# Optimization experiments

Measured on AMD Instinct MI355X. Metric: run time of the kernel, lower is better.

The kernel has to match this reference:

```python
import math
import jax, jax.numpy as jnp
from jax import lax
import numpy as np


D_MODEL = 1024
BATCH = 2
SEQ = 8192
DEPTH = 2

N_META = 16
CHUNK = 128
PAD = CHUNK
ROPE_THETA = 10000.0
EPS = 1e-6
LB_FLOOR = 1e-30
RET_HEADS = 4
RET_DK = 128
RET_DV = 256
HG_HEADS = 8
HG_DK = 128
HG_DV = 128
DA_HEADS = 8
DA_DH = 64
DA_DV = 2 * DA_DH
N_BRANCH = 3
BRANCH_WIDTH = 1024
D_FF = 2816
CONV_W = 3
Q_BLOCK = 128
MASK_VALUE = -1e30
RET_QK_W = RET_HEADS * RET_DK
RET_V_W = RET_HEADS * RET_DV
HG_K_W = HG_HEADS * HG_DK
HG_V_W = HG_HEADS * HG_DV
DA_QK_W = DA_HEADS * 2 * DA_DH
DA_V_W = DA_HEADS * DA_DV
IN_SPLITS = (RET_QK_W, RET_QK_W, RET_V_W, RET_V_W, HG_K_W, HG_K_W, HG_V_W, HG_V_W, DA_QK_W, DA_QK_W, DA_V_W, N_BRANCH * D_MODEL)
IN_WIDTH = sum(IN_SPLITS)
F32 = jnp.float32


def _rms(x):
    xf = x.astype(F32)
    return xf * lax.rsqrt(jnp.mean(xf * xf, axis=-1, keepdims=True) + EPS)


def rms_norm(x, g):
    return (_rms(x) * g.astype(F32)).astype(x.dtype)


def rope(x, pos):
    d = x.shape[-1]
    inv = ROPE_THETA ** (-jnp.arange(0, d, 2, dtype=F32) / d)
    ang = pos.astype(F32)[:, None] * inv[None, :]
    cos = jnp.cos(ang)[None, :, None, :]
    sin = jnp.sin(ang)[None, :, None, :]
    x1, x2 = jnp.split(x, 2, axis=-1)
    return jnp.concatenate([x1 * cos - x2 * sin, x2 * cos + x1 * sin], axis=-1)


def to_chunks(x):
    b, l = x.shape[:2]
    return jnp.swapaxes(x.reshape((b, l // CHUNK, CHUNK) + x.shape[2:]), 0, 1)


def from_chunks(x):
    n, b = x.shape[:2]
    return jnp.swapaxes(x, 0, 1).reshape((b, n * CHUNK) + x.shape[3:])


def retention(q, k, v, gate, valid, pos):
    b = q.shape[0]
    q = rope(q, pos)
    k = jnp.where(valid[None, :, None, None], rope(k, pos) * RET_DK ** -0.5, 0.0)
    log_g = jnp.log1p(-jnp.exp2(-5.0 - jnp.arange(RET_HEADS, dtype=F32)))
    idx = jnp.arange(CHUNK, dtype=F32)
    gap = idx[:, None] - idx[None, :]
    intra = jnp.where(gap >= 0, jnp.exp(log_g[:, None, None] * jnp.maximum(gap, 0.0)), 0.0)
    q_dec = jnp.exp(log_g[:, None] * (idx[None, :] + 1.0))
    k_dec = jnp.exp(log_g[:, None] * (CHUNK - 1.0 - idx[None, :]))
    c_dec = jnp.exp(log_g * CHUNK)[None, :, None, None]

    def step(state, xs):
        qc, kc, vc = xs
        s = jnp.einsum('bqhd,bkhd->bhqk', qc, kc) * intra[None]
        o = jnp.einsum('bhqk,bkhe->bqhe', s, vc) + jnp.einsum('bqhd,hq,bhde->bqhe', qc, q_dec, state)
        state = c_dec * state + jnp.einsum('bkhd,hk,bkhe->bhde', kc, k_dec, vc)
        return state, o

    s0 = jnp.zeros((b, RET_HEADS, RET_DK, RET_DV), F32)
    _, o = lax.scan(step, s0, (to_chunks(q), to_chunks(k), to_chunks(v)))
    o = _rms(from_chunks(o)) * jax.nn.silu(gate)
    return o.reshape(b, -1, RET_V_W)


def hgrn2(q, f_logit, inp, gate, lb, valid):
    b = q.shape[0]
    lbh = lb.reshape(HG_HEADS, HG_DK)
    log_f = jnp.logaddexp(jnp.log(jnp.maximum(lbh, LB_FLOOR)), jnp.log1p(-lbh) + jax.nn.log_sigmoid(f_logit))
    k = (1.0 - lbh) * jax.nn.sigmoid(-f_logit)
    v = jnp.where(valid[None, :, None, None], inp, 0.0)
    causal = jnp.tril(jnp.ones((CHUNK, CHUNK), bool))[None, :, :, None, None]

    def step(state, xs):
        qc, kc, vc, lfc = xs
        cb = jnp.cumsum(lfc, axis=1)
        rel = cb[:, :, None] - cb[:, None, :]
        dec = jnp.where(causal, jnp.exp(jnp.where(causal, rel, 0.0)), 0.0)
        a = jnp.einsum('bqhd,bkhd,bqkhd->bhqk', qc, kc, dec)
        o = jnp.einsum('bhqk,bkhe->bqhe', a, vc) + jnp.einsum('bqhd,bhde->bqhe', qc * jnp.exp(cb), state)
        c_end = cb[:, -1]
        state = jnp.exp(c_end)[..., None] * state + jnp.einsum('bkhd,bkhe->bhde', kc * jnp.exp(c_end[:, None] - cb), vc)
        return state, o

    s0 = jnp.zeros((b, HG_HEADS, HG_DK, HG_DV), F32)
    _, o = lax.scan(step, s0, (to_chunks(q), to_chunks(k), to_chunks(v), to_chunks(log_f)))
    o = _rms(from_chunks(o)) * jax.nn.silu(gate)
    return o.reshape(b, -1, HG_V_W)


def diff_attention(q, k, v, lam_p, subln_g, lambda_init, valid, pos):
    b, l = q.shape[:2]
    lp = lam_p.astype(F32)
    lam = jnp.exp(jnp.sum(lp[0] * lp[1])) - jnp.exp(jnp.sum(lp[2] * lp[3])) + lambda_init
    q = rope(q.reshape(b, l, 2 * DA_HEADS, DA_DH), pos).reshape(b, l, DA_HEADS, 2, DA_DH) * DA_DH ** -0.5
    k = rope(k.reshape(b, l, 2 * DA_HEADS, DA_DH), pos).reshape(b, l, DA_HEADS, 2, DA_DH)
    n_blk = l // Q_BLOCK
    q_blocks = jnp.swapaxes(q.reshape(b, n_blk, Q_BLOCK, DA_HEADS, 2, DA_DH), 0, 1)
    key_pos = jnp.arange(l)

    def block(args):
        qb, bi = args
        s = jnp.einsum('bqhmd,bkhmd->bhmqk', qb, k)
        q_pos = bi * Q_BLOCK + jnp.arange(Q_BLOCK)
        allowed = (key_pos[None, :] <= q_pos[:, None]) & valid[None, :]
        p = jax.nn.softmax(jnp.where(allowed, s, MASK_VALUE), axis=-1)
        w = p[:, :, 0] - lam * p[:, :, 1]
        return jnp.einsum('bhqk,bkhe->bqhe', w, v)

    o = lax.map(block, (q_blocks, jnp.arange(n_blk)))
    o = jnp.swapaxes(o, 0, 1).reshape(b, l, DA_HEADS, DA_DV)
    o = _rms(o) * subln_g.astype(F32) * (1.0 - lambda_init)
    return o.reshape(b, l, DA_V_W)


def mixer(hn, w_in, w_branch, w_out, lb, lam_p, subln_g, lambda_init, valid, pos):
    b, l, _ = hn.shape
    proj = (hn @ w_in).astype(F32)
    offs = [int(o) for o in np.cumsum(IN_SPLITS)[:-1]]
    rq, rk, rv, rg, hq, hf, hi, hg, dq, dk, dv, mg = jnp.split(proj, offs, axis=-1)
    o_ret = retention(rq.reshape(b, l, RET_HEADS, RET_DK), rk.reshape(b, l, RET_HEADS, RET_DK),
                      rv.reshape(b, l, RET_HEADS, RET_DV), rg.reshape(b, l, RET_HEADS, RET_DV), valid, pos)
    o_hg = hgrn2(hq.reshape(b, l, HG_HEADS, HG_DK), hf.reshape(b, l, HG_HEADS, HG_DK),
                 hi.reshape(b, l, HG_HEADS, HG_DV), hg.reshape(b, l, HG_HEADS, HG_DV), lb, valid)
    o_da = diff_attention(dq.reshape(b, l, DA_HEADS, 2, DA_DH), dk.reshape(b, l, DA_HEADS, 2, DA_DH),
                          dv.reshape(b, l, DA_HEADS, DA_DV), lam_p, subln_g, lambda_init, valid, pos)
    branches = jnp.stack([o_ret, o_hg, o_da], axis=2)
    y_b = jnp.einsum('blnc,ncd->blnd', branches, w_branch.astype(F32))
    gates = jax.nn.sigmoid(mg.reshape(b, l, N_BRANCH, D_MODEL))
    y = jnp.sum(gates * y_b, axis=2)
    return y.astype(hn.dtype) @ w_out


def conv_ffn(hn, w_ffn_in, conv_w, conv_b, w_ffn_out, valid):
    l = hn.shape[1]
    u = jnp.where(valid[None, :, None], hn @ w_ffn_in, 0.0)
    up = jnp.pad(u, ((0, 0), (CONV_W - 1, 0), (0, 0)))
    c = conv_b + sum(conv_w[j] * up[:, j:j + l] for j in range(CONV_W))
    gate, val = jnp.split(c, 2, axis=-1)
    return (jax.nn.silu(gate) * val) @ w_ffn_out


def setup_inputs(seed: int = 0) -> dict:
    key = jax.random.key(seed)
    ks = jax.random.split(key, 16)

    def nrm(k, shape, scale):
        return jax.random.normal(k, shape, F32) * scale

    return {
        'x': nrm(ks[0], (BATCH, SEQ, D_MODEL), 1.0),
        'meta': nrm(ks[1], (N_META, D_MODEL), 1.0),
        'norm_mix_g': 1.0 + nrm(ks[2], (DEPTH, D_MODEL), 0.02),
        'w_in': nrm(ks[3], (DEPTH, D_MODEL, IN_WIDTH), D_MODEL ** -0.5),
        'w_branch': nrm(ks[4], (DEPTH, N_BRANCH, BRANCH_WIDTH, D_MODEL), BRANCH_WIDTH ** -0.5),
        'w_out': nrm(ks[5], (DEPTH, D_MODEL, D_MODEL), D_MODEL ** -0.5),
        'hg_lb': nrm(ks[6], (DEPTH, HG_K_W), 0.1),
        'da_lambda': nrm(ks[7], (DEPTH, 4, DA_DH), 0.1),
        'da_subln_g': 1.0 + nrm(ks[8], (DEPTH, DA_DV), 0.02),
        'norm_ffn_g': 1.0 + nrm(ks[9], (DEPTH, D_MODEL), 0.02),
        'w_ffn_in': nrm(ks[10], (DEPTH, D_MODEL, 2 * D_FF), D_MODEL ** -0.5),
        'ffn_conv_w': nrm(ks[11], (DEPTH, CONV_W, 2 * D_FF), CONV_W ** -0.5),
        'ffn_conv_b': nrm(ks[12], (DEPTH, 2 * D_FF), 0.01),
        'w_ffn_out': nrm(ks[13], (DEPTH, D_FF, D_MODEL), D_FF ** -0.5),
        'norm_final_g': 1.0 + nrm(ks[14], (D_MODEL,), 0.02),
    }


def reference(x, meta, norm_mix_g, w_in, w_branch, w_out, hg_lb, da_lambda, da_subln_g,
              norm_ffn_g, w_ffn_in, ffn_conv_w, ffn_conv_b, w_ffn_out, norm_final_g):
    b, s, d = x.shape
    l = PAD + s
    h = jnp.concatenate([jnp.zeros((b, PAD - N_META, d), x.dtype),
                         jnp.broadcast_to(meta[None].astype(x.dtype), (b, N_META, d)), x], axis=1)
    t = jnp.arange(l)
    valid = t >= PAD - N_META
    pos = t - (PAD - N_META)
    lb_soft = jax.nn.softmax(hg_lb.astype(F32), axis=0)
    lbs = jnp.cumsum(lb_soft, axis=0) - lb_soft[0]
    for li in range(DEPTH):
        lambda_init = 0.8 - 0.6 * math.exp(-0.3 * li)
        h = h + mixer(rms_norm(h, norm_mix_g[li]), w_in[li], w_branch[li], w_out[li], lbs[li],
                      da_lambda[li], da_subln_g[li], lambda_init, valid, pos)
        h = h + conv_ffn(rms_norm(h, norm_ffn_g[li]), w_ffn_in[li], ffn_conv_w[li], ffn_conv_b[li],
                         w_ffn_out[li], valid)
    h = rms_norm(h, norm_final_g)
    return h[:, PAD:]
```

## Files before the change

### kernel.hip

```cpp
#include <hip/hip_runtime.h>
#include <hip/hip_cooperative_groups.h>
#include <cstdio>
#include <cstdint>
namespace cg = cooperative_groups;

typedef unsigned short bf16_t;
typedef __attribute__((ext_vector_type(8))) short bf16x8;
typedef __attribute__((ext_vector_type(4))) short bf16x4;
typedef __attribute__((ext_vector_type(4))) float f32x4;
typedef __attribute__((ext_vector_type(4))) unsigned u32x4;

#define DEV __device__ __forceinline__
#define MFMA(a, b, c) __builtin_amdgcn_mfma_f32_16x16x32_bf16(a, b, c, 0, 0, 0)

constexpr int LT = 8320;
constexpr int NCH = 65;
constexpr int NTHR = 512;
constexpr int LDS_BYTES = 144 * 1024;
constexpr int INW = 13312;
constexpr int DFF = 2816;

constexpr size_t SZ_ACT = (size_t)LT * 1024 * 2;
constexpr size_t OFF_WIN = 0;
constexpr size_t OFF_WB = OFF_WIN + (size_t)INW * 1024 * 2;
constexpr size_t OFF_WO = OFF_WB + (size_t)3 * 1024 * 1024 * 2;
constexpr size_t OFF_WFI = OFF_WO + (size_t)1024 * 1024 * 2;
constexpr size_t OFF_WFO = OFF_WFI + (size_t)5632 * 1024 * 2;
constexpr size_t OFF_H = OFF_WFO + (size_t)1024 * 2816 * 2;
constexpr size_t OFF_HN = OFF_H + (size_t)2 * 128 * 1024 * 4;
constexpr size_t OFF_R128 = OFF_HN + SZ_ACT;
constexpr size_t OFF_R64 = OFF_R128 + (size_t)LT * 64 * 8;
constexpr size_t OFF_CTR = OFF_R64 + (size_t)LT * 32 * 8;
constexpr size_t OFF_ARENA = OFF_CTR + 256;
constexpr size_t OFF_RQ = OFF_ARENA;
constexpr size_t OFF_RK = OFF_RQ + SZ_ACT / 2;
constexpr size_t OFF_RKT = OFF_RK + SZ_ACT / 2;
constexpr size_t OFF_RVT = OFF_RKT + SZ_ACT / 2;
constexpr size_t OFF_HQ = OFF_RVT + SZ_ACT;
constexpr size_t OFF_HK = OFF_HQ + SZ_ACT;
constexpr size_t OFF_HCB = OFF_HK + SZ_ACT;
constexpr size_t OFF_HKET = OFF_HCB + 2 * SZ_ACT;
constexpr size_t OFF_HVT = OFF_HKET + SZ_ACT;
constexpr size_t OFF_DQ = OFF_HVT + SZ_ACT;
constexpr size_t OFF_DK = OFF_DQ + SZ_ACT;
constexpr size_t OFF_DVT = OFF_DK + SZ_ACT;
constexpr size_t OFF_ORET = OFF_DVT + SZ_ACT;
constexpr size_t OFF_OHG = OFF_ORET + SZ_ACT;
constexpr size_t OFF_STR = OFF_OHG + SZ_ACT;
constexpr size_t OFF_STH = OFF_STR + SZ_ACT;
constexpr size_t OFF_HDEC = OFF_STH + SZ_ACT;
constexpr size_t OFF_END = OFF_HDEC + (size_t)65 * 1024 * 4;
constexpr size_t OFF_G = OFF_RQ;
constexpr size_t OFF_Y = OFF_HK;
constexpr size_t OFF_ODA = OFF_HKET;
constexpr size_t OFF_U = OFF_ARENA;
constexpr size_t OFF_GF = OFF_U + (size_t)LT * 5632 * 2;

struct Params {
  const float* in[15];
  float* out;
  unsigned char* ws;
};

DEV int get_tid() { int t = threadIdx.x; asm volatile("" : "+v"(t)); return t; }
DEV int get_bid() { int b = blockIdx.x; asm volatile("" : "+s"(b)); return b; }
DEV float* hrow(const Params& p, int b, int t) {
  return (t < 128) ? (float*)(p.ws + OFF_H) + (size_t)(b * 128 + t) * 1024 : p.out + ((size_t)b * 8192 + (t - 128)) * 1024;
}
typedef __bf16 hwbf16x2 __attribute__((ext_vector_type(2)));
typedef float hwf32x2 __attribute__((ext_vector_type(2)));
DEV unsigned pack2(float a, float b) {
  hwf32x2 f = {a, b};
  hwbf16x2 h = __builtin_convertvector(f, hwbf16x2);
  return __builtin_bit_cast(unsigned, h);
}
DEV bf16_t f2bf(float f) { return (bf16_t)(pack2(f, f) & 0xffffu); }
DEV float bf2f(bf16_t h) { return __uint_as_float(((unsigned)h) << 16); }
DEV uint2 pack4(f32x4 v) { uint2 r; r.x = pack2(v[0], v[1]); r.y = pack2(v[2], v[3]); return r; }
DEV float silu_f(float x) { return x / (1.f + __expf(-x)); }
DEV float sigmoid_f(float x) { return 1.f / (1.f + __expf(-x)); }
DEV float ex2(float x) { return __builtin_amdgcn_exp2f(x); }
DEV bf16x8 ldfrag(const bf16_t* base, int stride, int row, int k) {
  return *(const bf16x8*)(base + row * stride + k);
}

template <int BN, bool TRANS>
DEV void gemm_compute(f32x4 (&acc)[2][BN / 32], const bf16_t* as, const bf16_t* bs) {
  constexpr int NJ = BN / 32, LS = 72;
#pragma unroll
  for (int ks = 0; ks < 2; ks++) {
    bf16x8 a0 = *(const bf16x8*)(as + ks * 32);
    bf16x8 a1 = *(const bf16x8*)(as + 16 * LS + ks * 32);
#pragma unroll
    for (int j = 0; j < NJ; j++) {
      bf16x8 bb = *(const bf16x8*)(bs + j * 16 * LS + ks * 32);
      if (TRANS) {
        acc[0][j] = MFMA(a0, bb, acc[0][j]);
        acc[1][j] = MFMA(a1, bb, acc[1][j]);
      } else {
        acc[0][j] = MFMA(bb, a0, acc[0][j]);
        acc[1][j] = MFMA(bb, a1, acc[1][j]);
      }
    }
  }
}

template <int BN, bool TRANS>
DEV void gemm_acc(f32x4 (&acc)[2][BN / 32], const bf16_t* __restrict__ A, int lda,
                  const bf16_t* __restrict__ Bt, int ldb, int K, bf16_t* lds) {
  constexpr int LS = 72, A_SZ = 128 * LS, B_SZ = BN * LS, NB = BN / 64;
  const int tid = get_tid(), lane = tid & 63, wave = tid >> 6, wm = wave >> 1, wn = wave & 1;
  const int lr = lane & 15, lg = lane >> 4;
  bf16_t* As = lds;
  bf16_t* Bs = lds + 2 * A_SZ;
  const int crow = tid >> 3, ckc = (tid & 7) * 8;
  const bf16_t* ga = A + (size_t)crow * lda + ckc;
  const bf16_t* gb = Bt + (size_t)crow * ldb + ckc;
  u32x4 ra0, ra1, rb0, rb1, rb2, rb3;
#define GLOAD(k0)                                                        \
  ra0 = *(const u32x4*)(ga + (k0));                                      \
  ra1 = *(const u32x4*)(ga + (size_t)64 * lda + (k0));                   \
  rb0 = *(const u32x4*)(gb + (k0));                                      \
  rb1 = *(const u32x4*)(gb + (size_t)64 * ldb + (k0));                   \
  if (NB == 4) {                                                         \
    rb2 = *(const u32x4*)(gb + (size_t)128 * ldb + (k0));                \
    rb3 = *(const u32x4*)(gb + (size_t)192 * ldb + (k0));                \
  }
#define LSTORE(buf)                                                      \
  *(u32x4*)(As + (buf) * A_SZ + crow * LS + ckc) = ra0;                  \
  *(u32x4*)(As + (buf) * A_SZ + (crow + 64) * LS + ckc) = ra1;           \
  *(u32x4*)(Bs + (buf) * B_SZ + crow * LS + ckc) = rb0;                  \
  *(u32x4*)(Bs + (buf) * B_SZ + (crow + 64) * LS + ckc) = rb1;           \
  if (NB == 4) {                                                         \
    *(u32x4*)(Bs + (buf) * B_SZ + (crow + 128) * LS + ckc) = rb2;        \
    *(u32x4*)(Bs + (buf) * B_SZ + (crow + 192) * LS + ckc) = rb3;        \
  }
  const int nk = K / 64;
  const int aoff = (wm * 32 + lr) * LS + lg * 8;
  const int boff = (wn * (BN / 2) + lr) * LS + lg * 8;
  GLOAD(0)
  __syncthreads();
  LSTORE(0)
  GLOAD(64)
  __syncthreads();
  for (int kt = 0; kt < nk; kt++) {
    const int cur = kt & 1;
    LSTORE(cur ^ 1)
    {
      const int kn = (kt + 2 < nk) ? kt + 2 : nk - 1;
      GLOAD(kn * 64)
    }
    gemm_compute<BN, TRANS>(acc, As + cur * A_SZ + aoff, Bs + cur * B_SZ + boff);
    __syncthreads();
  }
#undef GLOAD
#undef LSTORE
}

DEV void gemm256_compute(f32x4 (&acc)[4][8], const bf16_t* as, const bf16_t* bs) {
  constexpr int LS = 72;
#pragma unroll
  for (int ks = 0; ks < 2; ks++) {
    bf16x8 a[4];
#pragma unroll
    for (int i = 0; i < 4; i++) a[i] = *(const bf16x8*)(as + i * 16 * LS + ks * 32);
#pragma unroll
    for (int j = 0; j < 8; j++) {
      bf16x8 bb = *(const bf16x8*)(bs + j * 16 * LS + ks * 32);
#pragma unroll
      for (int i = 0; i < 4; i++) acc[i][j] = MFMA(bb, a[i], acc[i][j]);
    }
  }
}

DEV void gemm256_acc(f32x4 (&acc)[4][8], const bf16_t* __restrict__ A, int lda, int m_valid,
                     const bf16_t* __restrict__ Bt, int ldb, int K, bf16_t* lds) {
  constexpr int LS = 72, T_SZ = 256 * LS;
  const int tid = get_tid(), lane = tid & 63, wave = tid >> 6, wm = wave >> 1, wn = wave & 1;
  const int lr = lane & 15, lg = lane >> 4;
  bf16_t* As = lds;
  bf16_t* Bs = lds + 2 * T_SZ;
  const int crow = tid >> 3, ckc = (tid & 7) * 8;
  const bf16_t* ga0 = A + (size_t)min(crow, m_valid - 1) * lda + ckc;
  const bf16_t* ga1 = A + (size_t)min(crow + 64, m_valid - 1) * lda + ckc;
  const bf16_t* ga2 = A + (size_t)min(crow + 128, m_valid - 1) * lda + ckc;
  const bf16_t* ga3 = A + (size_t)min(crow + 192, m_valid - 1) * lda + ckc;
  const bf16_t* gb = Bt + (size_t)crow * ldb + ckc;
  u32x4 ra0, ra1, ra2, ra3, rb0, rb1, rb2, rb3;
#define GLOAD(k0)                                                        \
  ra0 = *(const u32x4*)(ga0 + (k0));                                     \
  ra1 = *(const u32x4*)(ga1 + (k0));                                     \
  ra2 = *(const u32x4*)(ga2 + (k0));                                     \
  ra3 = *(const u32x4*)(ga3 + (k0));                                     \
  rb0 = *(const u32x4*)(gb + (k0));                                      \
  rb1 = *(const u32x4*)(gb + (size_t)64 * ldb + (k0));                   \
  rb2 = *(const u32x4*)(gb + (size_t)128 * ldb + (k0));                  \
  rb3 = *(const u32x4*)(gb + (size_t)192 * ldb + (k0));
#define LSTORE(buf)                                                      \
  *(u32x4*)(As + (buf) * T_SZ + crow * LS + ckc) = ra0;                  \
  *(u32x4*)(As + (buf) * T_SZ + (crow + 64) * LS + ckc) = ra1;           \
  *(u32x4*)(As + (buf) * T_SZ + (crow + 128) * LS + ckc) = ra2;          \
  *(u32x4*)(As + (buf) * T_SZ + (crow + 192) * LS + ckc) = ra3;          \
  *(u32x4*)(Bs + (buf) * T_SZ + crow * LS + ckc) = rb0;                  \
  *(u32x4*)(Bs + (buf) * T_SZ + (crow + 64) * LS + ckc) = rb1;           \
  *(u32x4*)(Bs + (buf) * T_SZ + (crow + 128) * LS + ckc) = rb2;          \
  *(u32x4*)(Bs + (buf) * T_SZ + (crow + 192) * LS + ckc) = rb3;
  const int nk = K / 64;
  const int aoff = (wm * 64 + lr) * LS + lg * 8;
  const int boff = (wn * 128 + lr) * LS + lg * 8;
  GLOAD(0)
  __syncthreads();
  LSTORE(0)
  GLOAD(64)
  __syncthreads();
  for (int kt = 0; kt < nk; kt++) {
    const int cur = kt & 1;
    LSTORE(cur ^ 1)
    {
      const int kn = (kt + 2 < nk) ? kt + 2 : nk - 1;
      GLOAD(kn * 64)
    }
    gemm256_compute(acc, As + cur * T_SZ + aoff, Bs + cur * T_SZ + boff);
    __syncthreads();
  }
#undef GLOAD
#undef LSTORE
}

DEV void tconv_tile(const float* __restrict__ src, int K, int N, bf16_t* __restrict__ dst, int tk, int tn, float* tile) {
  const int tid = get_tid();
  const int r = tid >> 4, c4 = (tid & 15) * 4;
#pragma unroll
  for (int i = 0; i < 2; i++) {
    const int rr = r + i * 32;
    float4 v = *(const float4*)(src + (size_t)(tk * 64 + rr) * N + tn * 64 + c4);
    tile[rr * 65 + c4 + 0] = v.x; tile[rr * 65 + c4 + 1] = v.y; tile[rr * 65 + c4 + 2] = v.z; tile[rr * 65 + c4 + 3] = v.w;
  }
  __syncthreads();
  const int n = tid >> 3, k8 = (tid & 7) * 8;
  uint4 o;
  o.x = pack2(tile[(k8 + 0) * 65 + n], tile[(k8 + 1) * 65 + n]);
  o.y = pack2(tile[(k8 + 2) * 65 + n], tile[(k8 + 3) * 65 + n]);
  o.z = pack2(tile[(k8 + 4) * 65 + n], tile[(k8 + 5) * 65 + n]);
  o.w = pack2(tile[(k8 + 6) * 65 + n], tile[(k8 + 7) * 65 + n]);
  *(uint4*)(dst + (size_t)(tn * 64 + n) * K + tk * 64 + k8) = o;
  __syncthreads();
}

DEV void phase_convert(const Params& p, int layer, unsigned char* lds) {
  unsigned char* ws = p.ws;
  float* tile = (float*)lds;
  for (int item = get_bid(); item < 6464; item += gridDim.x) {
    const float* src; bf16_t* dst; int K, N, idx;
    if (item < 3328) { idx = item; src = p.in[3] + (size_t)layer * 1024 * INW; K = 1024; N = INW; dst = (bf16_t*)(ws + OFF_WIN); }
    else if (item < 3328 + 768) { idx = item - 3328; int br = idx >> 8; idx &= 255; src = p.in[4] + ((size_t)layer * 3 + br) * 1024 * 1024; K = 1024; N = 1024; dst = (bf16_t*)(ws + OFF_WB) + (size_t)br * 1024 * 1024; }
    else if (item < 3328 + 1024) { idx = item - 4096; src = p.in[5] + (size_t)layer * 1024 * 1024; K = 1024; N = 1024; dst = (bf16_t*)(ws + OFF_WO); }
    else if (item < 4352 + 1408) { idx = item - 4352; src = p.in[10] + (size_t)layer * 1024 * 5632; K = 1024; N = 5632; dst = (bf16_t*)(ws + OFF_WFI); }
    else { idx = item - 5760; src = p.in[13] + (size_t)layer * 2816 * 1024; K = 2816; N = 1024; dst = (bf16_t*)(ws + OFF_WFO); }
    const int ntn = N / 64;
    tconv_tile(src, K, N, dst, idx / ntn, idx % ntn, tile);
  }
}

DEV void phase_init(const Params& p) {
  unsigned char* ws = p.ws;
  const int gt = get_bid() * NTHR + get_tid(), gs = gridDim.x * NTHR;
  for (int idx = gt; idx < 2 * LT * 256; idx += gs) {
    const int row = idx >> 8, c4 = (idx & 255) * 4;
    const int b = row / LT, t = row - b * LT;
    float4 v;
    if (t < 112) v = make_float4(0.f, 0.f, 0.f, 0.f);
    else if (t < 128) v = *(const float4*)(p.in[1] + (size_t)(t - 112) * 1024 + c4);
    else v = *(const float4*)(p.in[0] + ((size_t)b * 8192 + (t - 128)) * 1024 + c4);
    *(float4*)(hrow(p, b, t) + c4) = v;
  }
  float2* R128 = (float2*)(ws + OFF_R128);
  float2* R64 = (float2*)(ws + OFF_R64);
  for (int idx = gt; idx < LT * 96; idx += gs) {
    const int t = idx / 96, f = idx - t * 96;
    float inv;
    if (f < 64) inv = powf(10000.f, -(float)(2 * f) / 128.f);
    else inv = powf(10000.f, -(float)(2 * (f - 64)) / 64.f);
    const float ang = (float)(t - 112) * inv;
    const double ad = (double)ang;
    const double n = rint(ad * 0.15915494309189535);
    const float rr = (float)(ad - n * 6.283185307179586);
    float2 cs; cs.x = __cosf(rr); cs.y = __sinf(rr);
    if (f < 64) R128[(size_t)t * 64 + f] = cs; else R64[(size_t)t * 32 + (f - 64)] = cs;
  }
}

DEV void phase_norm(const Params& p, int b, const float* __restrict__ g, bf16_t* __restrict__ dst) {
  const int lane = get_tid() & 63, wave = get_tid() >> 6;
  for (int row = get_bid() * 8 + wave; row < LT; row += gridDim.x * 8) {
    const float* src = hrow(p, b, row);
    float4 v[4]; float ss = 0.f;
#pragma unroll
    for (int k = 0; k < 4; k++) { v[k] = *(const float4*)(src + k * 256 + lane * 4); ss += v[k].x * v[k].x + v[k].y * v[k].y + v[k].z * v[k].z + v[k].w * v[k].w; }
#pragma unroll
    for (int o = 1; o < 64; o <<= 1) ss += __shfl_xor(ss, o);
    const float rs = rsqrtf(ss * (1.f / 1024.f) + 1e-6f);
#pragma unroll
    for (int k = 0; k < 4; k++) {
      float4 gg = *(const float4*)(g + k * 256 + lane * 4);
      uint2 o; o.x = pack2(v[k].x * rs * gg.x, v[k].y * rs * gg.y); o.y = pack2(v[k].z * rs * gg.z, v[k].w * rs * gg.w);
      *(uint2*)(dst + (size_t)row * 1024 + k * 256 + lane * 4) = o;
    }
  }
}

DEV void phase_final(const Params& p) {
  const float* g = p.in[14];
  const int lane = get_tid() & 63, wave = get_tid() >> 6;
  for (int row = get_bid() * 8 + wave; row < 2 * 8192; row += gridDim.x * 8) {
    const float* src = p.out + (size_t)row * 1024;
    float4 v[4]; float ss = 0.f;
#pragma unroll
    for (int k = 0; k < 4; k++) { v[k] = *(const float4*)(src + k * 256 + lane * 4); ss += v[k].x * v[k].x + v[k].y * v[k].y + v[k].z * v[k].z + v[k].w * v[k].w; }
#pragma unroll
    for (int o = 1; o < 64; o <<= 1) ss += __shfl_xor(ss, o);
    const float rs = rsqrtf(ss * (1.f / 1024.f) + 1e-6f);
#pragma unroll
    for (int k = 0; k < 4; k++) {
      float4 gg = *(const float4*)(g + k * 256 + lane * 4);
      float4 o = make_float4(v[k].x * rs * gg.x, v[k].y * rs * gg.y, v[k].z * rs * gg.z, v[k].w * rs * gg.w);
      *(float4*)(p.out + (size_t)row * 1024 + k * 256 + lane * 4) = o;
    }
  }
}

DEV void tile_map(int it, int MT, int NG, int& mt, int& nt) {
  const int ng = it / (MT * NG), rem = it - ng * (MT * NG);
  mt = rem / NG; nt = ng * NG + (rem - mt * NG);
}
DEV int vblock() { const int b = get_bid(), G = (int)gridDim.x; return ((G & 7) == 0) ? (b & 7) * (G >> 3) + (b >> 3) : b; }

// ... 715 lines not shown
    for (int j = 0; j < 4; j++)
#pragma unroll
      for (int r = 0; r < 4; r++) ss += o[i][j][r] * o[i][j][r];
    ss += __shfl_xor(ss, 16);
    ss += __shfl_xor(ss, 32);
    if (lg == 0) RED[(wm * 32 + i * 16 + lr) * 2 + wn] = ss;
  }
  __syncthreads();
#pragma unroll
  for (int i = 0; i < 2; i++) {
    const int q = wm * 32 + i * 16 + lr;
    const float rs = rsqrtf((RED[q * 2] + RED[q * 2 + 1]) * (1.f / 128.f) + 1e-6f);
#pragma unroll
    for (int j = 0; j < 4; j++) {
      f32x4 v = o[i][j];
#pragma unroll
      for (int r = 0; r < 4; r++) v[r] *= rs;
      *(uint2*)(OHG + (size_t)(t0 + q) * 1024 + colb + wn * 64 + j * 16 + lg * 4) = pack4(v);
    }
  }
}

DEV void phase_O(const Params& p, int layer, int qidx, unsigned char* ldsraw) {
  bf16_t* lds = (bf16_t*)ldsraw;
  int* ctr = (int*)(p.ws + OFF_CTR) + qidx;
  int* sitem = (int*)(ldsraw + LDS_BYTES - 16);
  const float* lp = p.in[7] + layer * 256;
  float d0 = 0.f, d1 = 0.f;
  for (int i = 0; i < 64; i++) { d0 += lp[i] * lp[64 + i]; d1 += lp[128 + i] * lp[192 + i]; }
  int ly = layer; asm volatile("" : "+s"(ly));
  const float li = (ly == 0) ? 0.2f : 0.35550906759f;
  const float lam = __uint_as_float(__builtin_amdgcn_readfirstlane(__float_as_uint(__expf(d0) - __expf(d1) + li)));
  const int tid0 = get_tid();
  for (;;) {
    __syncthreads();
    if (tid0 == 0) *sitem = atomicAdd(ctr, 1);
    __syncthreads();
    const int item = __builtin_amdgcn_readfirstlane(*sitem);
    if (item >= 1300) break;
    if (item < 520) attn_item(p, layer, item & 7, 64 - (item >> 3), lam, lds);
    else if (item < 780) ret_item(p, (item - 520) & 3, (item - 520) >> 2, lds);
    else hg_item(p, (item - 780) & 7, (item - 780) >> 3, lds);
  }
}

DEV void phase_G(const Params& p, unsigned char* ldsraw) {
  unsigned char* ws = p.ws;
  bf16_t* lds = (bf16_t*)ldsraw;
  const bf16_t* HN = (const bf16_t*)(ws + OFF_HN);
  const bf16_t* WIN = (const bf16_t*)(ws + OFF_WIN);
  for (int item = vblock(); item < 33 * 20; item += gridDim.x) {
    int nt, mt; tile_map(item, 33, 4, mt, nt);
    int n0, cb; bf16_t* dst; int ld; bool gate;
    if (nt < 4) { n0 = 2048 + nt * 256; cb = nt * 256; dst = (bf16_t*)(ws + OFF_ORET); ld = 1024; gate = true; }
    else if (nt < 8) { n0 = 6144 + (nt - 4) * 256; cb = (nt - 4) * 256; dst = (bf16_t*)(ws + OFF_OHG); ld = 1024; gate = true; }
    else { n0 = 10240 + (nt - 8) * 256; cb = (nt - 8) * 256; dst = (bf16_t*)(ws + OFF_G); ld = 3072; gate = false; }
    f32x4 acc[4][8];
#pragma unroll
    for (int i = 0; i < 4; i++)
#pragma unroll
      for (int j = 0; j < 8; j++) acc[i][j] = (f32x4){0.f, 0.f, 0.f, 0.f};
    gemm256_acc(acc, HN + (size_t)mt * 256 * 1024, 1024, LT - mt * 256, WIN + (size_t)n0 * 1024, 1024, 1024, lds);
    const int tid = get_tid(), lane = tid & 63, wave = tid >> 6, wm = wave >> 1, wn = wave & 1; const int lr = lane & 15, lg = lane >> 4;
#pragma unroll
    for (int i = 0; i < 4; i++) {
      const int t = mt * 256 + wm * 64 + i * 16 + lr;
      if (t < LT) {
#pragma unroll
        for (int j = 0; j < 8; j++) {
          bf16_t* d = dst + (size_t)t * ld + cb + wn * 128 + j * 16 + lg * 4;
          f32x4 v;
          if (gate) {
            uint2 ov = *(const uint2*)d;
            v[0] = bf2f((bf16_t)(ov.x & 0xffff)) * silu_f(acc[i][j][0]);
            v[1] = bf2f((bf16_t)(ov.x >> 16)) * silu_f(acc[i][j][1]);
            v[2] = bf2f((bf16_t)(ov.y & 0xffff)) * silu_f(acc[i][j][2]);
            v[3] = bf2f((bf16_t)(ov.y >> 16)) * silu_f(acc[i][j][3]);
          } else {
#pragma unroll
            for (int r = 0; r < 4; r++) v[r] = sigmoid_f(acc[i][j][r]);
          }
          *(uint2*)d = pack4(v);
        }
      }
    }
  }
}

DEV f32x4 mini_gemm16(const bf16_t* __restrict__ A16, int lda, const bf16_t* __restrict__ Bt16, int ldb, int k0, int klen, int lane) {
  const int lr = lane & 15, lg = lane >> 4;
  const bf16_t* pa = A16 + (size_t)lr * lda + k0 + lg * 8;
  const bf16_t* pb = Bt16 + (size_t)lr * ldb + k0 + lg * 8;
  f32x4 acc = (f32x4){0.f, 0.f, 0.f, 0.f};
#pragma unroll 4
  for (int k = 0; k < klen; k += 32) {
    bf16x8 a = *(const bf16x8*)(pa + k);
    bf16x8 b = *(const bf16x8*)(pb + k);
    acc = MFMA(b, a, acc);
  }
  return acc;
}

DEV void phase_Y(const Params& p, unsigned char* ldsraw) {
  unsigned char* ws = p.ws;
  bf16_t* lds = (bf16_t*)ldsraw;
  const bf16_t* WB = (const bf16_t*)(ws + OFF_WB);
  const bf16_t* G = (const bf16_t*)(ws + OFF_G);
  bf16_t* Y = (bf16_t*)(ws + OFF_Y);
  for (int item = vblock(); item < 64 * 8 + 64; item += gridDim.x) {
    if (item >= 512) {
      const int lane = get_tid() & 63, wave = get_tid() >> 6, lr = lane & 15, lg = lane >> 4;
      const int n0 = (item - 512) * 16;
      f32x4* red = (f32x4*)ldsraw;
      __syncthreads();
#pragma unroll 1
      for (int br = 0; br < 3; br++) {
        const bf16_t* Ab = (const bf16_t*)(ws + (br == 0 ? OFF_ORET : (br == 1 ? OFF_OHG : OFF_ODA))) + (size_t)112 * 1024;
        red[(br * 8 + wave) * 64 + lane] = mini_gemm16(Ab, 1024, WB + ((size_t)br * 1024 + n0) * 1024, 1024, wave * 128, 128, lane);
      }
      __syncthreads();
      if (wave == 0) {
        f32x4 y = (f32x4){0.f, 0.f, 0.f, 0.f};
#pragma unroll
        for (int br = 0; br < 3; br++) {
          f32x4 a = red[(br * 8) * 64 + lane];
#pragma unroll
          for (int w = 1; w < 8; w++) a += red[(br * 8 + w) * 64 + lane];
          uint2 gv = *(const uint2*)(G + (size_t)(112 + lr) * 3072 + br * 1024 + n0 + lg * 4);
          y[0] += bf2f((bf16_t)(gv.x & 0xffff)) * a[0];
          y[1] += bf2f((bf16_t)(gv.x >> 16)) * a[1];
          y[2] += bf2f((bf16_t)(gv.y & 0xffff)) * a[2];
          y[3] += bf2f((bf16_t)(gv.y >> 16)) * a[3];
        }
        *(uint2*)(Y + (size_t)(112 + lr) * 1024 + n0 + lg * 4) = pack4(y);
      }
      continue;
    }
    int nt, mt; tile_map(item, 64, 4, mt, nt); mt += 1;
    f32x4 y[2][4];
#pragma unroll
    for (int i = 0; i < 2; i++)
#pragma unroll
      for (int j = 0; j < 4; j++) y[i][j] = (f32x4){0.f, 0.f, 0.f, 0.f};
#pragma unroll 1
    for (int br = 0; br < 3; br++) {
      const bf16_t* Ab = (const bf16_t*)(ws + (br == 0 ? OFF_ORET : (br == 1 ? OFF_OHG : OFF_ODA))) + (size_t)mt * 128 * 1024;
      f32x4 acc[2][4];
#pragma unroll
      for (int i = 0; i < 2; i++)
#pragma unroll
        for (int j = 0; j < 4; j++) acc[i][j] = (f32x4){0.f, 0.f, 0.f, 0.f};
      gemm_acc<128, false>(acc, Ab, 1024, WB + ((size_t)br * 1024 + nt * 128) * 1024, 1024, 1024, lds);
      const int tid = get_tid(), lane = tid & 63, wave = tid >> 6, wm = wave >> 1, wn = wave & 1; const int lr = lane & 15, lg = lane >> 4;
#pragma unroll
      for (int i = 0; i < 2; i++) {
        const int t = mt * 128 + wm * 32 + i * 16 + lr;
#pragma unroll
        for (int j = 0; j < 4; j++) {
          uint2 gv = *(const uint2*)(G + (size_t)t * 3072 + br * 1024 + nt * 128 + wn * 64 + j * 16 + lg * 4);
          y[i][j][0] += bf2f((bf16_t)(gv.x & 0xffff)) * acc[i][j][0];
          y[i][j][1] += bf2f((bf16_t)(gv.x >> 16)) * acc[i][j][1];
          y[i][j][2] += bf2f((bf16_t)(gv.y & 0xffff)) * acc[i][j][2];
          y[i][j][3] += bf2f((bf16_t)(gv.y >> 16)) * acc[i][j][3];
        }
      }
    }
    const int tid = get_tid(), lane = tid & 63, wave = tid >> 6, wm = wave >> 1, wn = wave & 1; const int lr = lane & 15, lg = lane >> 4;
#pragma unroll
    for (int i = 0; i < 2; i++) {
      const int t = mt * 128 + wm * 32 + i * 16 + lr;
#pragma unroll
      for (int j = 0; j < 4; j++)
        *(uint2*)(Y + (size_t)t * 1024 + nt * 128 + wn * 64 + j * 16 + lg * 4) = pack4(y[i][j]);
    }
  }
}

DEV void phase_resid(const Params& p, int b, const bf16_t* A, int K, const bf16_t* Wt, unsigned char* ldsraw) {
  bf16_t* lds = (bf16_t*)ldsraw;
  for (int item = vblock(); item < 64 * 8 + 64; item += gridDim.x) {
    if (item >= 512) {
      const int lane = get_tid() & 63, wave = get_tid() >> 6, lr = lane & 15, lg = lane >> 4;
      const int n0 = (item - 512) * 16;
      f32x4* red = (f32x4*)ldsraw;
      const int ks = K >> 3;
      __syncthreads();
      red[wave * 64 + lane] = mini_gemm16(A + (size_t)112 * K, K, Wt + (size_t)n0 * K, K, wave * ks, ks, lane);
      __syncthreads();
      if (wave == 0) {
        f32x4 a = red[lane];
#pragma unroll
        for (int w = 1; w < 8; w++) a += red[w * 64 + lane];
        float4* d = (float4*)(hrow(p, b, 112 + lr) + n0 + lg * 4);
        float4 v = *d;
        v.x += a[0]; v.y += a[1]; v.z += a[2]; v.w += a[3];
        *d = v;
      }
      continue;
    }
    int nt, mt; tile_map(item, 64, 4, mt, nt); mt += 1;
    f32x4 acc[2][4];
#pragma unroll
    for (int i = 0; i < 2; i++)
#pragma unroll
      for (int j = 0; j < 4; j++) acc[i][j] = (f32x4){0.f, 0.f, 0.f, 0.f};
    gemm_acc<128, false>(acc, A + (size_t)mt * 128 * K, K, Wt + (size_t)nt * 128 * K, K, K, lds);
    const int tid = get_tid(), lane = tid & 63, wave = tid >> 6, wm = wave >> 1, wn = wave & 1; const int lr = lane & 15, lg = lane >> 4;
#pragma unroll
    for (int i = 0; i < 2; i++) {
      const int t = mt * 128 + wm * 32 + i * 16 + lr;
#pragma unroll
      for (int j = 0; j < 4; j++) {
        float4* d = (float4*)(hrow(p, b, t) + nt * 128 + wn * 64 + j * 16 + lg * 4);
        float4 v = *d;
        v.x += acc[i][j][0]; v.y += acc[i][j][1]; v.z += acc[i][j][2]; v.w += acc[i][j][3];
        *d = v;
      }
    }
  }
}

DEV void phase_F1(const Params& p, unsigned char* ldsraw) {
  unsigned char* ws = p.ws;
  bf16_t* lds = (bf16_t*)ldsraw;
  const bf16_t* HN = (const bf16_t*)(ws + OFF_HN);
  const bf16_t* WFI = (const bf16_t*)(ws + OFF_WFI);
  bf16_t* U = (bf16_t*)(ws + OFF_U);
  for (int item = vblock(); item < 33 * 22; item += gridDim.x) {
    int nt, mt; tile_map(item, 33, 2, mt, nt);
    f32x4 acc[4][8];
#pragma unroll
    for (int i = 0; i < 4; i++)
#pragma unroll
      for (int j = 0; j < 8; j++) acc[i][j] = (f32x4){0.f, 0.f, 0.f, 0.f};
    gemm256_acc(acc, HN + (size_t)mt * 256 * 1024, 1024, LT - mt * 256, WFI + (size_t)nt * 256 * 1024, 1024, 1024, lds);
    const int tid = get_tid(), lane = tid & 63, wave = tid >> 6, wm = wave >> 1, wn = wave & 1; const int lr = lane & 15, lg = lane >> 4;
#pragma unroll
    for (int i = 0; i < 4; i++) {
      const int t = mt * 256 + wm * 64 + i * 16 + lr;
      if (t < LT) {
        const float vm = (t >= 112) ? 1.f : 0.f;
#pragma unroll
        for (int j = 0; j < 8; j++) {
          f32x4 v = acc[i][j];
#pragma unroll
          for (int r = 0; r < 4; r++) v[r] *= vm;
          *(uint2*)(U + (size_t)t * 5632 + nt * 256 + wn * 128 + j * 16 + lg * 4) = pack4(v);
        }
      }
    }
  }
}

DEV void unpack8(const u32x4 v, float (&f)[8]) {
#pragma unroll
  for (int k = 0; k < 4; k++) { f[2 * k] = bf2f((bf16_t)(v[k] & 0xffff)); f[2 * k + 1] = bf2f((bf16_t)(v[k] >> 16)); }
}
DEV void phase_conv(const Params& p, int layer) {
  unsigned char* ws = p.ws;
  const bf16_t* U = (const bf16_t*)(ws + OFF_U);
  bf16_t* GF = (bf16_t*)(ws + OFF_GF);
  const float* cw = p.in[11] + (size_t)layer * 3 * 5632;
  const float* cbias = p.in[12] + (size_t)layer * 5632;
  for (int idx = get_bid() * NTHR + get_tid(); idx < (LT / 8) * 352; idx += gridDim.x * NTHR) {
    const int tb = idx / 352, c8 = (idx - tb * 352) * 8;
    const int t0 = tb * 8;
    float wg[3][8], wv[3][8], bg[8], bv[8];
#pragma unroll
    for (int k = 0; k < 8; k++) {
      bg[k] = cbias[c8 + k]; bv[k] = cbias[2816 + c8 + k];
#pragma unroll
      for (int j = 0; j < 3; j++) { wg[j][k] = cw[j * 5632 + c8 + k]; wv[j][k] = cw[j * 5632 + 2816 + c8 + k]; }
    }
    float g0[8], g1[8], v0[8], v1[8];
    if (t0 >= 2) {
      unpack8(*(const u32x4*)(U + (size_t)(t0 - 2) * 5632 + c8), g0);
      unpack8(*(const u32x4*)(U + (size_t)(t0 - 2) * 5632 + 2816 + c8), v0);
      unpack8(*(const u32x4*)(U + (size_t)(t0 - 1) * 5632 + c8), g1);
      unpack8(*(const u32x4*)(U + (size_t)(t0 - 1) * 5632 + 2816 + c8), v1);
    } else {
#pragma unroll
      for (int k = 0; k < 8; k++) { g0[k] = 0.f; g1[k] = 0.f; v0[k] = 0.f; v1[k] = 0.f; }
    }
#pragma unroll
    for (int tt = 0; tt < 8; tt++) {
      float g2[8], v2[8];
      unpack8(*(const u32x4*)(U + (size_t)(t0 + tt) * 5632 + c8), g2);
      unpack8(*(const u32x4*)(U + (size_t)(t0 + tt) * 5632 + 2816 + c8), v2);
      float og[8];
#pragma unroll
      for (int k = 0; k < 8; k++) {
        const float gg = bg[k] + wg[0][k] * g0[k] + wg[1][k] * g1[k] + wg[2][k] * g2[k];
        const float vv = bv[k] + wv[0][k] * v0[k] + wv[1][k] * v1[k] + wv[2][k] * v2[k];
        og[k] = silu_f(gg) * vv;
        g0[k] = g1[k]; g1[k] = g2[k]; v0[k] = v1[k]; v1[k] = v2[k];
      }
      u32x4 o;
      o[0] = pack2(og[0], og[1]); o[1] = pack2(og[2], og[3]); o[2] = pack2(og[4], og[5]); o[3] = pack2(og[6], og[7]);
      *(u32x4*)(GF + (size_t)(t0 + tt) * 2816 + c8) = o;
    }
  }
}

__global__ void __launch_bounds__(NTHR) fwd_megakernel(Params p) {
  extern __shared__ __attribute__((aligned(16))) unsigned char lds[];
  cg::grid_group grid = cg::this_grid();
  unsigned bar_target = 0;
  unsigned* bar_word = (unsigned*)(p.ws + OFF_CTR) + 32;
#define GRID_SYNC() do { \
    asm volatile("s_waitcnt vmcnt(0) lgkmcnt(0)" ::: "memory"); \
    __syncthreads(); \
    bar_target += gridDim.x; \
    if (threadIdx.x == 0) { \
      __builtin_amdgcn_fence(__ATOMIC_RELEASE, "agent"); \
      asm volatile("s_waitcnt vmcnt(0)" ::: "memory"); \
      __hip_atomic_fetch_add(bar_word, 1u, __ATOMIC_RELAXED, __HIP_MEMORY_SCOPE_AGENT); \
      while (__hip_atomic_load(bar_word, __ATOMIC_RELAXED, __HIP_MEMORY_SCOPE_AGENT) < bar_target) __builtin_amdgcn_s_sleep(1); \
      __builtin_amdgcn_fence(__ATOMIC_ACQUIRE, "agent"); \
      asm volatile("s_waitcnt vmcnt(0)" ::: "memory"); \
    } \
    __syncthreads(); \
  } while (0)
  grid.sync();
  unsigned char* ws = p.ws;
  phase_init(p);
  phase_convert(p, 0, lds);
  GRID_SYNC();
  for (int layer = 0; layer < 2; layer++) {
    if (layer == 1) { phase_convert(p, 1, lds); GRID_SYNC(); }
    for (int b = 0; b < 2; b++) {
      phase_norm(p, b, p.in[2] + layer * 1024, (bf16_t*)(ws + OFF_HN));
      GRID_SYNC();
      phase_projA(p, layer, lds);
      GRID_SYNC();
      phase_U(p, lds);
      GRID_SYNC();
      phase_scan(p);
      GRID_SYNC();
      phase_O(p, layer, layer * 2 + b, lds);
      GRID_SYNC();
      phase_G(p, lds);
      GRID_SYNC();
      phase_Y(p, lds);
      GRID_SYNC();
      phase_resid(p, b, (const bf16_t*)(ws + OFF_Y), 1024, (const bf16_t*)(ws + OFF_WO), lds);
      GRID_SYNC();
      phase_norm(p, b, p.in[9] + layer * 1024, (bf16_t*)(ws + OFF_HN));
      GRID_SYNC();
      phase_F1(p, lds);
      GRID_SYNC();
      phase_conv(p, layer);
      GRID_SYNC();
      phase_resid(p, b, (const bf16_t*)(ws + OFF_GF), DFF, (const bf16_t*)(ws + OFF_WFO), lds);
      GRID_SYNC();
    }
  }
  phase_final(p);
}

extern "C" void kernel_launch(void* const* d_in, const int* in_sizes, int n_in, void* d_out, int out_size,
                              void* d_ws, size_t ws_size, hipStream_t stream) {
  static int grid_blocks = 0;
  if (grid_blocks == 0) {
    if (n_in != 15 || ws_size < OFF_END) {
      fprintf(stderr, "kernel_launch: need 15 inputs and %zu bytes of workspace, got %d and %zu\n", (size_t)OFF_END, n_in, ws_size);
      grid_blocks = -1; return;
    }
    int dev = 0, cus = 0, per_cu = 0;
    hipGetDevice(&dev);
    hipDeviceGetAttribute(&cus, hipDeviceAttributeMultiprocessorCount, dev);
    if (hipFuncSetAttribute((const void*)fwd_megakernel, hipFuncAttributeMaxDynamicSharedMemorySize, LDS_BYTES) != hipSuccess) {
      fprintf(stderr, "kernel_launch: hipFuncSetAttribute failed\n"); grid_blocks = -1; return;
    }
    hipOccupancyMaxActiveBlocksPerMultiprocessor(&per_cu, (const void*)fwd_megakernel, NTHR, LDS_BYTES);
    if (per_cu < 1) per_cu = 1;
    if (per_cu > 1) per_cu = 1;
    grid_blocks = cus * per_cu;
  }
  if (grid_blocks < 0) return;
  hipMemsetAsync((char*)d_ws + OFF_CTR, 0, 256, stream);
  Params p{};
  for (int i = 0; i < 15; i++) p.in[i] = (const float*)d_in[i];
  p.out = (float*)d_out;
  p.ws = (unsigned char*)d_ws;
  void* args[] = {&p};
  hipError_t e = hipLaunchCooperativeKernel((const void*)fwd_megakernel, dim3(grid_blocks), dim3(NTHR), args, LDS_BYTES, stream);
  if (e != hipSuccess) fprintf(stderr, "cooperative launch failed: %s (grid %d)\n", hipGetErrorString(e), grid_blocks);
}
```

Before: 5.961 ms.

## Replace flat atomic grid barrier with hierarchical per-XCD barrier

```diff
diff --git a/kernel.hip b/kernel.hip
--- a/kernel.hip
+++ b/kernel.hip
@@ -31,7 +31,9 @@
 constexpr size_t OFF_R128 = OFF_HN + SZ_ACT;
 constexpr size_t OFF_R64 = OFF_R128 + (size_t)LT * 64 * 8;
 constexpr size_t OFF_CTR = OFF_R64 + (size_t)LT * 32 * 8;
-constexpr size_t OFF_ARENA = OFF_CTR + 256;
+constexpr size_t OFF_XBAR = OFF_CTR + 256;
+constexpr size_t XBAR_BYTES = 3456 * 4;
+constexpr size_t OFF_ARENA = OFF_XBAR + XBAR_BYTES;
 constexpr size_t OFF_RQ = OFF_ARENA;
 constexpr size_t OFF_RK = OFF_RQ + SZ_ACT / 2;
 constexpr size_t OFF_RKT = OFF_RK + SZ_ACT / 2;
@@ -1353,25 +1355,76 @@
   }
 }
 
+#define XB_TMO      128
+#define XB_XCNT(j)  (256  + 64 * (j))
+#define XB_XSUB(j)  (1280 + 64 * (j))
+#define XB_XGEN(j)  (2304 + 64 * (j))
+#define XB_TOP      3328
+#define XB_TOPGEN   3392
+#define XB_SPIN_CAP (1u << 18)
+#define LAS __attribute__((address_space(3)))
+DEV unsigned xb_ld(unsigned* p) { return __hip_atomic_load(p, __ATOMIC_RELAXED, __HIP_MEMORY_SCOPE_AGENT); }
+DEV unsigned xb_add(unsigned* p, unsigned v) { return __hip_atomic_fetch_add(p, v, __ATOMIC_RELAXED, __HIP_MEMORY_SCOPE_AGENT); }
+DEV unsigned xb_xcc_id() { return (unsigned)__builtin_amdgcn_s_getreg((3 << 11) | 20) & 0xFu; }
+#define XB_SPIN(cond, bar) do { unsigned _sp = 0; while (cond) { __builtin_amdgcn_s_sleep(1); \
+    if ((++_sp & 255u) == 0u) { if (xb_ld(&(bar)[XB_TMO])) break; if (_sp > XB_SPIN_CAP) { atomicAdd(&(bar)[XB_TMO], 1u); break; } } } } while (0)
+struct XcdBarrier { unsigned* bar; unsigned x; volatile LAS unsigned* st; };
+DEV XcdBarrier xcd_barrier_post(unsigned* bar, volatile LAS unsigned* st) {
+  XcdBarrier b; b.bar = bar; b.x = xb_xcc_id(); b.st = st;
+  if (threadIdx.x == 0) (void)xb_add(&bar[XB_XCNT(b.x)], 1u);
+  return b;
+}
+DEV void xcd_barrier_complete(unsigned* bar, unsigned x, unsigned& nloc, unsigned& nx) {
+  const unsigned G = gridDim.x;
+  unsigned sum, cnt, mine, sp = 0u;
+  for (;;) {
+    sum = 0u; cnt = 0u; mine = 0u;
+#pragma unroll
+    for (unsigned j = 0; j < 16; ++j) { const unsigned c = xb_ld(&bar[XB_XCNT(j)]); sum += c; cnt += (c > 0u) ? 1u : 0u; mine = (j == x) ? c : mine; }
+    if (sum == G) break;
+    __builtin_amdgcn_s_sleep(1);
+    if ((++sp & 255u) == 0u) { if (xb_ld(&bar[XB_TMO])) break; if (sp > XB_SPIN_CAP) { atomicAdd(&bar[XB_TMO], 1u); break; } }
+  }
+  nloc = mine > 0u ? mine : 1u; nx = cnt > 0u ? cnt : 1u;
+}
+DEV void xcd_barrier(const XcdBarrier& b) {
+  asm volatile("s_waitcnt vmcnt(0)" ::: "memory");
+  __syncthreads();
+  if (threadIdx.x == 0) {
+    unsigned* bar = b.bar;
+    __builtin_amdgcn_s_waitcnt(0);
+    unsigned nloc = b.st[0], nx = b.st[1];
+    if (nloc == 0u) { xcd_barrier_complete(bar, b.x, nloc, nx); b.st[0] = nloc; b.st[1] = nx; }
+    const unsigned old = xb_add(&bar[XB_XSUB(b.x)], 1u);
+    const unsigned gen = old / nloc;
+    if (old + 1u == (gen + 1u) * nloc) {
+      __builtin_amdgcn_fence(__ATOMIC_RELEASE, "agent");
+      asm volatile("s_waitcnt vmcnt(0)" ::: "memory");
+      const unsigned og = xb_add(&bar[XB_TOP], 1u);
+      const unsigned tg = og / nx;
+      if (og + 1u == (tg + 1u) * nx) xb_add(&bar[XB_TOPGEN], 1u);
+      else XB_SPIN(xb_ld(&bar[XB_TOPGEN]) == tg, bar);
+      __builtin_amdgcn_fence(__ATOMIC_ACQUIRE, "agent");
+      xb_add(&bar[XB_XGEN(b.x)], 1u);
+      asm volatile("s_waitcnt vmcnt(0)" ::: "memory");
+    } else {
+      XB_SPIN(xb_ld(&bar[XB_XGEN(b.x)]) == gen, bar);
+      __builtin_amdgcn_fence(__ATOMIC_ACQUIRE, "agent");
+      asm volatile("s_waitcnt vmcnt(0)" ::: "memory");
+    }
+  }
+  __syncthreads();
+}
+
 __global__ void __launch_bounds__(NTHR) fwd_megakernel(Params p) {
   extern __shared__ __attribute__((aligned(16))) unsigned char lds[];
   cg::grid_group grid = cg::this_grid();
-  unsigned bar_target = 0;
-  unsigned* bar_word = (unsigned*)(p.ws + OFF_CTR) + 32;
-#define GRID_SYNC() do { \
-    asm volatile("s_waitcnt vmcnt(0) lgkmcnt(0)" ::: "memory"); \
-    __syncthreads(); \
-    bar_target += gridDim.x; \
-    if (threadIdx.x == 0) { \
-      __builtin_amdgcn_fence(__ATOMIC_RELEASE, "agent"); \
-      asm volatile("s_waitcnt vmcnt(0)" ::: "memory"); \
-      __hip_atomic_fetch_add(bar_word, 1u, __ATOMIC_RELAXED, __HIP_MEMORY_SCOPE_AGENT); \
-      while (__hip_atomic_load(bar_word, __ATOMIC_RELAXED, __HIP_MEMORY_SCOPE_AGENT) < bar_target) __builtin_amdgcn_s_sleep(1); \
-      __builtin_amdgcn_fence(__ATOMIC_ACQUIRE, "agent"); \
-      asm volatile("s_waitcnt vmcnt(0)" ::: "memory"); \
-    } \
-    __syncthreads(); \
-  } while (0)
+  volatile LAS unsigned* xst = (volatile LAS unsigned*)(lds + LDS_BYTES - 12);
+  if (threadIdx.x == 0) { xst[0] = 0u; xst[1] = 0u; }
+  __syncthreads();
+  (void)xcd_barrier_post((unsigned*)(p.ws + OFF_XBAR), xst);
+#define GRID_SYNC() do { XcdBarrier xb_; xb_.bar = (unsigned*)(p.ws + OFF_XBAR); xb_.x = xb_xcc_id(); \
+    xb_.st = (volatile LAS unsigned*)(lds + LDS_BYTES - 12); xcd_barrier(xb_); } while (0)
   grid.sync();
   unsigned char* ws = p.ws;
   phase_init(p);
@@ -1429,7 +1482,7 @@
     grid_blocks = cus * per_cu;
   }
   if (grid_blocks < 0) return;
-  hipMemsetAsync((char*)d_ws + OFF_CTR, 0, 256, stream);
+  hipMemsetAsync((char*)d_ws + OFF_CTR, 0, 256 + XBAR_BYTES, stream);
   Params p{};
   for (int i = 0; i < 15; i++) p.in[i] = (const float*)d_in[i];
   p.out = (float*)d_out;
```

Result: faster. 5.452 ms (-8.5%).
